# Kernel tuning notes

Measured on AMD Instinct MI355X. Metric: run time of the kernel, lower is better.

The kernel has to match this reference:

```python
import jax, jax.numpy as jnp
from jax import lax
import numpy as np

D_MODEL = 1024
BATCH = 4
SEQ = 4096
DEPTH = 1

N_MEM = 256
EPS = 1e-6
NEG = -1e30
ML_HEADS = 4
ML_DH = 128
ML_WIDTH = ML_HEADS * ML_DH
ML_CHUNK = 64
ML_CONV = 4
NSA_HEADS = 8
NSA_KV = 2
NSA_DH = 64
NSA_WIDTH = NSA_HEADS * NSA_DH
NSA_KV_WIDTH = NSA_KV * NSA_DH
CMP_LEN = 32
CMP_STRIDE = 16
CMP_HIDDEN = 256
SEL_LEN = 64
SEL_TOP = 16
WINDOW = 512
Q_BLOCK = 128
FORCE_BONUS = 1e3
XA_HEADS = 4
XA_DH = 128
XA_WIDTH = XA_HEADS * XA_DH
N_BRANCH = 3
BRANCH_WIDTH = 512
D_FF = 4 * D_MODEL
IN_SPLITS = (ML_WIDTH, ML_WIDTH, ML_WIDTH, ML_WIDTH, ML_HEADS, ML_HEADS,
             NSA_WIDTH, NSA_KV_WIDTH, NSA_KV_WIDTH, NSA_KV_WIDTH, NSA_KV_WIDTH, NSA_KV_WIDTH, NSA_KV_WIDTH,
             3 * NSA_HEADS, XA_WIDTH, N_BRANCH * D_MODEL)
D_IN = 4 * ML_WIDTH + 2 * ML_HEADS + NSA_WIDTH + 6 * NSA_KV_WIDTH + 3 * NSA_HEADS + XA_WIDTH + N_BRANCH * D_MODEL
ML_F_OFF = 4 * ML_WIDTH + ML_HEADS


def rmsnorm(x, g):
    xf = x.astype(jnp.float32)
    y = xf * lax.rsqrt(jnp.mean(xf * xf, axis=-1, keepdims=True) + EPS)
    return (y * g.astype(jnp.float32)).astype(x.dtype)


def alibi_slopes(n):
    return jnp.asarray(2.0 ** (-8.0 * np.arange(1, n + 1) / n), dtype=jnp.float32)


def causal_dwconv(x, w):
    K = w.shape[0]
    T = x.shape[1]
    xp = jnp.pad(x, ((0, 0), (K - 1, 0), (0, 0)))
    y = xp[:, K - 1:K - 1 + T] * w[0]
    for j in range(1, K):
        y = y + xp[:, K - 1 - j:K - 1 - j + T] * w[j]
    return y


def mlstm_chunkwise(q, k, v, i_pre, f_pre):
    f32 = jnp.float32
    B, T, H, Dh = q.shape
    L = ML_CHUNK
    NC = T // L
    def chunks(a):
        return a.astype(f32).reshape(B, NC, L, H, Dh).transpose(0, 3, 1, 2, 4)
    qc, kc, vc = chunks(q), chunks(k) * (Dh ** -0.5), chunks(v)
    li = i_pre.astype(f32).reshape(B, NC, L, H).transpose(0, 3, 1, 2)
    lf = jax.nn.log_sigmoid(f_pre.astype(f32)).reshape(B, NC, L, H).transpose(0, 3, 1, 2)
    b = jnp.cumsum(lf, axis=-1)
    g = b[..., -1]
    causal = np.tril(np.ones((L, L), dtype=bool))
    logD = jnp.where(causal, b[..., :, None] - b[..., None, :] + li[..., None, :], -jnp.inf)
    w_end = g[..., None] - b + li
    m_loc = jnp.max(w_end, axis=-1)
    e = jnp.exp(w_end - m_loc[..., None])
    A = jnp.einsum('bhcs,bhcsk,bhcsv->bhckv', e, kc, vc)
    nA = jnp.einsum('bhcs,bhcsk->bhck', e, kc)

    def step(carry, xs):
        C, n, m = carry
        g_c, m_c, A_c, nA_c = xs
        m_new = jnp.maximum(g_c + m, m_c)
        a = jnp.exp(g_c + m - m_new)
        bb = jnp.exp(m_c - m_new)
        C_new = a[..., None, None] * C + bb[..., None, None] * A_c
        n_new = a[..., None] * n + bb[..., None] * nA_c
        return (C_new, n_new, m_new), (C, n, m)

    init = (jnp.zeros((B, H, Dh, Dh), f32), jnp.zeros((B, H, Dh), f32), jnp.zeros((B, H), f32))
    xs = (jnp.moveaxis(g, 2, 0), jnp.moveaxis(m_loc, 2, 0), jnp.moveaxis(A, 2, 0), jnp.moveaxis(nA, 2, 0))
    _, (C_prev, n_prev, m_prev) = lax.scan(step, init, xs)
    C_prev = jnp.moveaxis(C_prev, 0, 2)
    n_prev = jnp.moveaxis(n_prev, 0, 2)
    m_prev = jnp.moveaxis(m_prev, 0, 2)
    inter_log = b + m_prev[..., None]
    m_t = jnp.maximum(inter_log, jnp.max(logD, axis=-1))
    S = jnp.einsum('bhctd,bhcsd->bhcts', qc, kc) * jnp.exp(logD - m_t[..., None])
    sc = jnp.exp(inter_log - m_t)
    num = jnp.einsum('bhcts,bhcsv->bhctv', S, vc) + sc[..., None] * jnp.einsum('bhctk,bhckv->bhctv', qc, C_prev)
    den = jnp.sum(S, axis=-1) + sc * jnp.einsum('bhctk,bhck->bhct', qc, n_prev)
    h = num / jnp.maximum(jnp.abs(den), jnp.exp(-m_t))[..., None]
    return h.transpose(0, 2, 3, 1, 4).reshape(B, T, H, Dh)


def compress_blocks(kv, pe, w1, w2):
    B, T, G, dh = kv.shape
    nb = (T - CMP_LEN) // CMP_STRIDE + 1
    idx = np.arange(nb)[:, None] * CMP_STRIDE + np.arange(CMP_LEN)[None, :]
    blk = kv[:, idx] + pe[:, None, :]
    blk = blk.transpose(0, 1, 3, 2, 4).reshape(B, nb, G, CMP_LEN * dh)
    return jax.nn.gelu(blk @ w1) @ w2


def nsa_attention(q, kc, vc, ks, vs, kw, vw, gates):
    f32 = jnp.float32
    B, T, H, dh = q.shape
    G = kc.shape[2]
    R = H // G
    nbc = kc.shape[1]
    nbs = T // SEL_LEN
    topn = min(SEL_TOP, nbs)
    scale = dh ** -0.5
    slopes = alibi_slopes(H).reshape(G, R)
    cmp_end = jnp.asarray(np.arange(nbc) * CMP_STRIDE + CMP_LEN - 1, jnp.int32)
    cs = np.arange(nbc) * CMP_STRIDE
    js = np.arange(nbs) * SEL_LEN
    overlap = jnp.asarray(((cs[:, None] < js[None, :] + SEL_LEN) & (cs[:, None] + CMP_LEN > js[None, :])).astype(np.float32))
    qg = q.astype(f32).reshape(B, T, G, R, dh)
    gg = gates.astype(f32).reshape(B, T, G, R, 3)
    kc = kc.astype(f32)
    vc = vc.astype(f32)
    ks_blk = ks.astype(f32).reshape(B, nbs, SEL_LEN, G, dh).transpose(0, 3, 1, 2, 4)
    vs_blk = vs.astype(f32).reshape(B, nbs, SEL_LEN, G, dh).transpose(0, 3, 1, 2, 4)
    kw_pad = jnp.pad(kw.astype(f32), ((0, 0), (WINDOW, 0), (0, 0), (0, 0)))
    vw_pad = jnp.pad(vw.astype(f32), ((0, 0), (WINDOW, 0), (0, 0), (0, 0)))
    b_ix = jnp.arange(B)[:, None, None, None]
    g_ix = jnp.arange(G)[None, None, :, None]
    blk_ids = jnp.arange(nbs)

    def one_block(c):
        t0 = c * Q_BLOCK
        qb = lax.dynamic_slice_in_dim(qg, t0, Q_BLOCK, axis=1) * scale
        gb = lax.dynamic_slice_in_dim(gg, t0, Q_BLOCK, axis=1)
        tpos = t0 + jnp.arange(Q_BLOCK)
        dist_c = tpos[:, None] - cmp_end[None, :]
        s_c = jnp.einsum('bqgrd,bngd->bqgrn', qb, kc) - slopes[:, :, None] * dist_c[:, None, None, :]
        ok_c = (dist_c >= 0)[:, None, None, :]
        p_c = jax.nn.softmax(jnp.where(ok_c, s_c, NEG), axis=-1) * ok_c
        o_c = jnp.einsum('bqgrn,bngd->bqgrd', p_c, vc)
        imp = jnp.einsum('bqgrn,nj->bqgj', p_c, overlap)
        cur = tpos // SEL_LEN
        sel_ok = (blk_ids[None, :] <= cur[:, None])[:, None, :]
        forced = ((blk_ids[None, :] == 0) | (blk_ids[None, :] == cur[:, None]) | (blk_ids[None, :] == cur[:, None] - 1))[:, None, :]
        score = jnp.where(sel_ok, imp + jnp.where(forced, FORCE_BONUS, 0.0), NEG)
        _, idx = lax.top_k(score, topn)
        k_sel = ks_blk[b_ix, g_ix, idx].reshape(B, Q_BLOCK, G, topn * SEL_LEN, dh)
        v_sel = vs_blk[b_ix, g_ix, idx].reshape(B, Q_BLOCK, G, topn * SEL_LEN, dh)
        kpos = (idx[..., None] * SEL_LEN + jnp.arange(SEL_LEN)).reshape(B, Q_BLOCK, G, topn * SEL_LEN)
        dist_s = tpos[None, :, None, None] - kpos
        s_s = jnp.einsum('bqgrd,bqgkd->bqgrk', qb, k_sel) - slopes[None, None, :, :, None] * dist_s[:, :, :, None, :]
        ok_s = (dist_s >= 0)[:, :, :, None, :]
        p_s = jax.nn.softmax(jnp.where(ok_s, s_s, NEG), axis=-1)
        o_s = jnp.einsum('bqgrk,bqgkd->bqgrd', p_s, v_sel)
        k_win = lax.dynamic_slice_in_dim(kw_pad, t0, Q_BLOCK + WINDOW, axis=1)
        v_win = lax.dynamic_slice_in_dim(vw_pad, t0, Q_BLOCK + WINDOW, axis=1)
        wpos = t0 - WINDOW + jnp.arange(Q_BLOCK + WINDOW)
        dist_w = tpos[:, None] - wpos[None, :]
        ok_w = ((dist_w >= 0) & (dist_w < WINDOW) & (wpos[None, :] >= 0))[:, None, None, :]
        s_w = jnp.einsum('bqgrd,bkgd->bqgrk', qb, k_win) - slopes[:, :, None] * dist_w[:, None, None, :]
        p_w = jax.nn.softmax(jnp.where(ok_w, s_w, NEG), axis=-1)
        o_w = jnp.einsum('bqgrk,bkgd->bqgrd', p_w, v_win)
        return gb[..., 0:1] * o_c + gb[..., 1:2] * o_s + gb[..., 2:3] * o_w

    out = lax.map(one_block, jnp.arange(T // Q_BLOCK))
    return jnp.moveaxis(out, 0, 1).reshape(B, T, H * dh)


def memory_cross_attention(q, mem_n, w_mem_kv):
    f32 = jnp.float32
    B, T, _ = q.shape
    M = mem_n.shape[1]
    kv = mem_n @ w_mem_kv
    mk, mv = jnp.split(kv, 2, axis=-1)
    qh = q.astype(f32).reshape(B, T, XA_HEADS, XA_DH) * (XA_DH ** -0.5)
    mk = mk.astype(f32).reshape(B, M, XA_HEADS, XA_DH)
    mv = mv.astype(f32).reshape(B, M, XA_HEADS, XA_DH)
    p = jax.nn.softmax(jnp.einsum('bthd,bmhd->bhtm', qh, mk), axis=-1)
    return jnp.einsum('bhtm,bmhd->bthd', p, mv).reshape(B, T, XA_WIDTH)


def hybrid_layer(h, mem, g_mix, w_in, b_in, ml_conv, ml_norm_g, cmp_pe, cmp_w1, cmp_w2,
                 g_mem, w_mem_kv, w_branch, w_out, g_ffn, w_ff1, w_ff2):
    f32 = jnp.float32
    B, T, _ = h.shape
    dt = h.dtype
    u = rmsnorm(h, g_mix)
    proj = u @ w_in + b_in
    splits = [int(s) for s in np.cumsum(IN_SPLITS)[:-1]]
    (ml_q, ml_k, ml_v, ml_o, ml_i, ml_f, ns_q, ns_kc, ns_vc, ns_ks, ns_vs, ns_kw, ns_vw,
     ns_g, xa_q, mg) = jnp.split(proj, splits, axis=-1)
    qk = jax.nn.silu(causal_dwconv(jnp.concatenate([ml_q, ml_k], axis=-1), ml_conv))
    mq, mk = jnp.split(qk, 2, axis=-1)
    hml = mlstm_chunkwise(mq.reshape(B, T, ML_HEADS, ML_DH), mk.reshape(B, T, ML_HEADS, ML_DH),
                          ml_v.reshape(B, T, ML_HEADS, ML_DH), ml_i, ml_f)
    hml = (hml * lax.rsqrt(jnp.mean(hml * hml, axis=-1, keepdims=True) + EPS)).reshape(B, T, ML_WIDTH)
    y_ml = (jax.nn.sigmoid(ml_o.astype(f32)) * hml * ml_norm_g.astype(f32)).astype(dt)
    kc = compress_blocks(ns_kc.reshape(B, T, NSA_KV, NSA_DH), cmp_pe[0], cmp_w1[0], cmp_w2[0])
    vc = compress_blocks(ns_vc.reshape(B, T, NSA_KV, NSA_DH), cmp_pe[1], cmp_w1[1], cmp_w2[1])
    y_nsa = nsa_attention(ns_q.reshape(B, T, NSA_HEADS, NSA_DH), kc, vc,
                          ns_ks.reshape(B, T, NSA_KV, NSA_DH), ns_vs.reshape(B, T, NSA_KV, NSA_DH),
                          ns_kw.reshape(B, T, NSA_KV, NSA_DH), ns_vw.reshape(B, T, NSA_KV, NSA_DH),
                          jax.nn.sigmoid(ns_g)).astype(dt)
    y_xa = memory_cross_attention(xa_q, rmsnorm(mem, g_mem), w_mem_kv).astype(dt)
    ys = jnp.stack([y_ml, y_nsa, y_xa], axis=2)
    ups = jnp.einsum('btjc,jcd->btjd', ys, w_branch)
    gates = jax.nn.sigmoid(mg.reshape(B, T, N_BRANCH, D_MODEL))
    merged = jnp.sum(gates * ups, axis=2)
    h = h + merged @ w_out
    a = rmsnorm(h, g_ffn) @ w_ff1
    return h + jnp.square(jax.nn.relu(a)) @ w_ff2


def setup_inputs(seed: int = 0) -> dict:
    key = jax.random.key(seed)
# ... rest of the reference not shown
```

## Files before the change

kernel.hip:

```cpp
#include <hip/hip_runtime.h>
#include <hip/hip_cooperative_groups.h>
#include <cstdio>
namespace cg = cooperative_groups;
#include <stdint.h>

typedef unsigned short bf16_t;
__device__ __forceinline__ float bf2f(bf16_t v) { return __uint_as_float(((unsigned)v) << 16); }
__device__ __forceinline__ bf16_t f2bf(float f) { unsigned u = __float_as_uint(f); return (bf16_t)((u + 0x7fffu + ((u >> 16) & 1u)) >> 16); }

constexpr int NB = 4, T = 4096, M = NB * T, D = 1024, DIN = 6944, FF = 4096;
constexpr float EPS = 1e-6f;
constexpr int C_MLI = 2048, C_NSG = 3336, C_MG = 3872;
constexpr int P_MLQ = 0, P_MLK = 512, P_MLV = 1024, P_MLO = 1536, P_NSQ = 2048, P_KC = 2560, P_VC = 2688, P_KS = 2816, P_VS = 2944, P_KW = 3072, P_VW = 3200, P_XAQ = 3328, PW = 3840;
constexpr size_t MiB = 1u << 20;
constexpr size_t WS_U = 40 * MiB;
constexpr size_t WS_P = 72 * MiB;
constexpr size_t WS_Y = 200 * MiB;
constexpr size_t WS_S32 = 248 * MiB;
constexpr size_t WS_MEMKV = 250 * MiB;
constexpr size_t WS_KC = 252 * MiB;
constexpr size_t WS_VC = 252 * MiB + 512 * 1024;
constexpr size_t WS_NA = 253 * MiB;
constexpr size_t WS_G = 253 * MiB + 512 * 1024;
constexpr size_t WS_MLOC = 253 * MiB + 512 * 1024 + 4096;
// ... 596 lines not shown
#pragma unroll 1
    for (int tile = 0; tile < 4; ++tile) {
        const NLAS char* Kb = lds + l_k(tile); const NLAS char* Vb = lds + l_v(tile);
        f32x4 s[4];
        { bf16x8 a[4][4];
#pragma unroll
          for (int kb = 0; kb < 4; ++kb)
#pragma unroll
              for (int ks = 0; ks < 4; ++ks) a[kb][ks] = *(const NLAS bf16x8*)(Kb + (kb * 16 + i) * RS + 16 * g + 64 * ks);
#pragma unroll
          for (int kb = 0; kb < 4; ++kb) s[kb] = mfma16(a[kb][0], qf[0], (f32x4){0.f, 0.f, 0.f, 0.f});
#pragma unroll
          for (int ks = 1; ks < 4; ++ks)
#pragma unroll
              for (int kb = 0; kb < 4; ++kb) s[kb] = mfma16(a[kb][ks], qf[ks], s[kb]); }
        float mt = -INFINITY;
#pragma unroll
        for (int kb = 0; kb < 4; ++kb)
#pragma unroll
            for (int r = 0; r < 4; ++r) { const float v = s[kb][r] * scale2; s[kb][r] = v; mt = fmaxf(mt, v); }
        mt = fmaxf(mt, __shfl_xor(mt, 16)); mt = fmaxf(mt, __shfl_xor(mt, 32));
        const float mn = fmaxf(mx, mt), alpha = __builtin_amdgcn_exp2f(mx - mn); float sum = 0.f;
#pragma unroll
        for (int kb = 0; kb < 4; ++kb)
#pragma unroll
            for (int r = 0; r < 4; ++r) { const float p = __builtin_amdgcn_exp2f(s[kb][r] - mn); s[kb][r] = p; sum += p; }
        l = l * alpha + sum; mx = mn;
#pragma unroll
        for (int db = 0; db < 8; ++db) o[db] = o[db] * alpha;
        const NLAS char* vb = Vb + (4 * g + (i >> 2)) * RS + (i & 3) * 8;
#pragma unroll
        for (int kk = 0; kk < 2; ++kk) {
            u32x4 pw; pw.x = pkbf(s[2 * kk][0], s[2 * kk][1]); pw.y = pkbf(s[2 * kk][2], s[2 * kk][3]); pw.z = pkbf(s[2 * kk + 1][0], s[2 * kk + 1][1]); pw.w = pkbf(s[2 * kk + 1][2], s[2 * kk + 1][3]);
            const bf16x8 pf = __builtin_bit_cast(bf16x8, pw);
            s16x4 lo[8], hi[8];
#pragma unroll
            for (int db = 0; db < 8; ++db) { const NLAS char* vp = vb + (2 * kk) * 16 * RS + db * 32; lo[db] = vtr(vp); hi[db] = vtr(vp + 16 * RS); }
#pragma unroll
            for (int db = 0; db < 8; ++db) o[db] = mfma16((bf16x8){lo[db][0], lo[db][1], lo[db][2], lo[db][3], hi[db][0], hi[db][1], hi[db][2], hi[db][3]}, pf, o[db]);
        }
    }
    l += __shfl_xor(l, 16); l += __shfl_xor(l, 32);
    const float inv = 1.f / l;
    bf16_t* yo = Yxa + m * 512 + h * 128 + 4 * g;
#pragma unroll
    for (int db = 0; db < 8; ++db) { u32x2 v; v.x = pkbf(o[db][0] * inv, o[db][1] * inv); v.y = pkbf(o[db][2] * inv, o[db][3] * inv); *(u32x2*)(yo + db * 16) = v; }
    __syncthreads();
}
__device__ __forceinline__ void memkv_tile(const bf16_t* MEMN, const bf16_t* Wmkv, bf16_t* MEMKV, int tile) {
    const int tid = threadIdx.x, lane = tid & 63, w = __builtin_amdgcn_readfirstlane(tid >> 6), i = lane & 15, g = lane >> 4;
    const int r0 = (tile >> 4) * 64 + (w >> 1) * 16, c0 = (tile & 15) * 64 + (w & 1) * 32;
    const bf16_t* ap = MEMN + (size_t)(r0 + i) * 1024 + 8 * g; const bf16_t* bp = Wmkv + (size_t)(c0 + i) * 1024 + 8 * g;
    f32x4 acc0 = (f32x4){0.f, 0.f, 0.f, 0.f}, acc1 = acc0;
#pragma unroll 1
    for (int k0 = 0; k0 < 32; k0 += 8) { bf16x8 a[8], b0[8], b1[8];
#pragma unroll
        for (int kk = 0; kk < 8; ++kk) { a[kk] = *(const bf16x8*)(ap + 32 * (k0 + kk)); b0[kk] = *(const bf16x8*)(bp + 32 * (k0 + kk)); b1[kk] = *(const bf16x8*)(bp + 16 * 1024 + 32 * (k0 + kk)); }
#pragma unroll
        for (int kk = 0; kk < 8; ++kk) { acc0 = mfma16(a[kk], b0[kk], acc0); acc1 = mfma16(a[kk], b1[kk], acc1); } }
#pragma unroll
    for (int r = 0; r < 4; ++r) { bf16_t* o = MEMKV + (size_t)(r0 + 4 * g + r) * 1024 + c0 + i; o[0] = f2bf(acc0[r]); o[16] = f2bf(acc1[r]); }
}
__device__ __forceinline__ void phase(NLAS char* lds, const bf16_t* P, const bf16_t* MEMKV, bf16_t* Yxa) {
#pragma unroll 1
    for (int u = blockIdx.x; u < 512; u += gridDim.x) unit(lds, P, MEMKV, Yxa, u >> 7, (u >> 5) & 3, u & 31);
}
}

namespace ml {
using nsa::bf16x8; using nsa::s16x4; using nsa::f32x4; using nsa::u32x4; using nsa::u32x2; using nsa::vtr; using nsa::mfma16; using nsa::pkbf;
constexpr int RS = 272, TB = 64 * RS, RSS = 144;
constexpr float KSCALE = 0.08838834764831845f;
__device__ __forceinline__ float scan_add(float v, int lane) {
#pragma unroll
    for (int o = 1; o < 64; o <<= 1) { const float u = __shfl_up(v, o); if (lane >= o) v += u; }
    return v; }
__device__ __forceinline__ float scan_max(float v, int lane) {
#pragma unroll
    for (int o = 1; o < 64; o <<= 1) { const float u = __shfl_up(v, o); if (lane >= o) v = fmaxf(v, u); }
    return v; }
__device__ __forceinline__ bf16x8 trpair(const NLAS char* p, int hi_off) { const s16x4 lo = vtr(p), hi = vtr(p + hi_off); return (bf16x8){lo[0], lo[1], lo[2], lo[3], hi[0], hi[1], hi[2], hi[3]}; }
__device__ __forceinline__ void load_conv(NLAS char* dst, const bf16_t* P, const float* cw, int colP, int cwc, size_t m0, int tseq0, int tid) {
    const int s = tid >> 3, c16 = (tid & 7) * 16;
#pragma unroll
    for (int half = 0; half < 2; ++half) { const int c = c16 + half * 8; float acc[8];
#pragma unroll
        for (int e = 0; e < 8; ++e) acc[e] = 0.f;
#pragma unroll
        for (int j = 0; j < 4; ++j) { if (tseq0 + s - j >= 0) { const u32x4 raw = *(const u32x4*)(P + (m0 + s - j) * PW + colP + c);
            const f32x4 w0 = *(const f32x4*)(cw + j * 1024 + cwc + c), w1 = *(const f32x4*)(cw + j * 1024 + cwc + c + 4);
            acc[0] += w0[0] * pg8::bflo(raw.x); acc[1] += w0[1] * pg8::bfhi(raw.x); acc[2] += w0[2] * pg8::bflo(raw.y); acc[3] += w0[3] * pg8::bfhi(raw.y);
            acc[4] += w1[0] * pg8::bflo(raw.z); acc[5] += w1[1] * pg8::bfhi(raw.z); acc[6] += w1[2] * pg8::bflo(raw.w); acc[7] += w1[3] * pg8::bfhi(raw.w); } }
#pragma unroll
        for (int e = 0; e < 8; ++e) acc[e] = acc[e] * __builtin_amdgcn_rcpf(1.f + __expf(-acc[e]));
        u32x4 o; o.x = pkbf(acc[0], acc[1]); o.y = pkbf(acc[2], acc[3]); o.z = pkbf(acc[4], acc[5]); o.w = pkbf(acc[6], acc[7]);
        *(NLAS u32x4*)(dst + s * RS + c * 2) = o; }
}
__device__ __forceinline__ void m1_unit(NLAS char* lds, const bf16_t* P, const float* cw, const float* S32, bf16_t* Abuf, float* NA, float* Gc, float* Mloc, int ci) {
    constexpr int L_K = 0, L_EV = TB, L_E = 2 * TB;
    const int tid = threadIdx.x, lane = tid & 63, w = __builtin_amdgcn_readfirstlane(tid >> 6), i = lane & 15, g = lane >> 4;
    const int c = ci & 63, bh = ci >> 6, h = bh & 3, b = bh >> 2; const size_t m0 = (size_t)b * T + c * 64;
    NLAS float* eS = (NLAS float*)(lds + L_E);
    if (w == 0) { const float fpre = S32[(m0 + lane) * 32 + 4 + h], ipre = S32[(m0 + lane) * 32 + h];
        const float bcs = scan_add(logsig(fpre), lane), gtot = __shfl(bcs, 63), wend = gtot - bcs + ipre, mloc = wave_max(wend);
        eS[lane] = __expf(wend - mloc) * KSCALE; if (lane == 0) { Gc[ci] = gtot; Mloc[ci] = mloc; } }
    load_conv(lds + L_K, P, cw, P_MLK + h * 128, 512 + h * 128, m0, c * 64, tid);
    __syncthreads();
    { const int s = tid >> 3, c16 = (tid & 7) * 16; const float es = eS[s]; const bf16_t* vp = P + (m0 + s) * PW + P_MLV + h * 128 + c16;
#pragma unroll
      for (int half = 0; half < 2; ++half) { const u32x4 raw = *(const u32x4*)(vp + half * 8); u32x4 o;
          o.x = pkbf(pg8::bflo(raw.x) * es, pg8::bfhi(raw.x) * es); o.y = pkbf(pg8::bflo(raw.y) * es, pg8::bfhi(raw.y) * es);
          o.z = pkbf(pg8::bflo(raw.z) * es, pg8::bfhi(raw.z) * es); o.w = pkbf(pg8::bflo(raw.w) * es, pg8::bfhi(raw.w) * es);
          *(NLAS u32x4*)(lds + L_EV + s * RS + (c16 + half * 8) * 2) = o; } }
    __syncthreads();
    f32x4 acc[8];
#pragma unroll
    for (int vb = 0; vb < 8; ++vb) acc[vb] = (f32x4){0.f, 0.f, 0.f, 0.f};
    const int rowoff = (4 * g + (i >> 2)) * RS + (i & 3) * 8;
#pragma unroll
    for (int kk = 0; kk < 2; ++kk) { const bf16x8 kf = trpair(lds + L_K + kk * 32 * RS + rowoff + w * 32, 16 * RS);
#pragma unroll
        for (int vb = 0; vb < 8; ++vb) acc[vb] = mfma16(trpair(lds + L_EV + kk * 32 * RS + rowoff + vb * 32, 16 * RS), kf, acc[vb]); }
    bf16_t* ap = Abuf + ((size_t)ci * 128 + w * 16 + i) * 128 + 4 * g;
#pragma unroll
    for (int vb = 0; vb < 8; ++vb) { u32x2 pk; pk.x = pkbf(acc[vb][0], acc[vb][1]); pk.y = pkbf(acc[vb][2], acc[vb][3]); *(u32x2*)(ap + vb * 16) = pk; }
    { const int k = tid >> 2, part = tid & 3; float n = 0.f;
#pragma unroll
      for (int s = 0; s < 16; ++s) n += eS[part * 16 + s] * bf2f(*(const NLAS bf16_t*)(lds + L_K + (part * 16 + s) * RS + k * 2));
      n += __shfl_xor(n, 1); n += __shfl_xor(n, 2); if (part == 0) NA[(size_t)ci * 128 + k] = n; }
    __syncthreads();
}
__device__ __forceinline__ void m2_items(bf16_t* Abuf, float* NA, const float* Gc, const float* Mloc, float* Mprev) {
    for (int it = blockIdx.x * blockDim.x + threadIdx.x; it < 16 * 128 * 64; it += gridDim.x * blockDim.x) {
        const int bh = it >> 13, kv2 = it & 8191, k = kv2 >> 6, v2 = kv2 & 63;
        float C0 = 0.f, C1 = 0.f, n = 0.f, m = 0.f;
        unsigned* base = (unsigned*)(Abuf + ((size_t)(bh * 64) * 128 + k) * 128 + v2 * 2);
#pragma unroll 1
        for (int c0 = 0; c0 < 64; c0 += 16) { unsigned A[16];
#pragma unroll
            for (int u = 0; u < 16; ++u) A[u] = base[(size_t)(c0 + u) * 8192];
#pragma unroll
            for (int u = 0; u < 16; ++u) { const int ci = bh * 64 + c0 + u; const float gg = Gc[ci], ml = Mloc[ci];
                const float mn = fmaxf(gg + m, ml), a = __expf(gg + m - mn), bb = __expf(ml - mn);
                base[(size_t)(c0 + u) * 8192] = pkbf(C0, C1); C0 = C0 * a + pg8::bflo(A[u]) * bb; C1 = C1 * a + pg8::bfhi(A[u]) * bb;
                if (v2 == 0) { const float nA = NA[(size_t)ci * 128 + k]; NA[(size_t)ci * 128 + k] = n; n = a * n + bb * nA; }
                if (kv2 == 0) Mprev[ci] = m;
                m = mn; } }
    }
}
__device__ __forceinline__ void m3_unit(NLAS char* lds, const bf16_t* P, const float* cw, const float* S32, const bf16_t* Cprev, const float* Nprev, const float* Mprev, const float* normg, bf16_t* Yml, int ci) {
    constexpr int L_Q = 0, L_K = TB, L_V = 2 * TB, L_C = 3 * TB, L_S = 5 * TB, L_F = L_S + 64 * RSS;
    const int tid = threadIdx.x, lane = tid & 63, w = __builtin_amdgcn_readfirstlane(tid >> 6), i = lane & 15, g = lane >> 4;
    const int c = ci & 63, bh = ci >> 6, h = bh & 3, b = bh >> 2; const size_t m0 = (size_t)b * T + c * 64;
    bf16_t ov[4][4]; float ng[4];
    { const int tb_ = w >> 1, vb0_ = (w & 1) * 4;
#pragma unroll
      for (int vb = 0; vb < 4; ++vb) { ng[vb] = normg[h * 128 + (vb0_ + vb) * 16 + i];
#pragma unroll
          for (int r = 0; r < 4; ++r) ov[vb][r] = P[(m0 + tb_ * 16 + 4 * g + r) * PW + P_MLO + h * 128 + (vb0_ + vb) * 16 + i]; } }
    NLAS float* F = (NLAS float*)(lds + L_F);
    NLAS float* rowf = F; NLAS float* colf = F + 64; NLAS float* scv = F + 128; NLAS float* emt = F + 192; NLAS float* qn = F + 256; NLAS float* nprev = F + 320; NLAS float* denp = F + 448; NLAS float* ssq = F + 576;
    if (w == 0) { const float fpre = S32[(m0 + lane) * 32 + 4 + h], ipre = S32[(m0 + lane) * 32 + h], mprev = Mprev[ci];
        const float bcs = scan_add(logsig(fpre), lane), u = ipre - bcs, pm = scan_max(u, lane), mt = bcs + fmaxf(mprev, pm);
        rowf[lane] = bcs - mt; colf[lane] = u; scv[lane] = __expf(bcs + mprev - mt); emt[lane] = __expf(-mt); }
    else if (w <= 2) nprev[tid - 64] = Nprev[(size_t)ci * 128 + tid - 64];
    load_conv(lds + L_Q, P, cw, P_MLQ + h * 128, h * 128, m0, c * 64, tid);
    load_conv(lds + L_K, P, cw, P_MLK + h * 128, 512 + h * 128, m0, c * 64, tid);
    { const int s = tid >> 3, c16 = (tid & 7) * 16; const bf16_t* vp = P + (m0 + s) * PW + P_MLV + h * 128 + c16;
      *(NLAS u32x4*)(lds + L_V + s * RS + c16 * 2) = *(const u32x4*)vp; *(NLAS u32x4*)(lds + L_V + s * RS + c16 * 2 + 16) = *(const u32x4*)(vp + 8); }
    { const int k = tid >> 2, v0 = (tid & 3) * 32; const bf16_t* cp = Cprev + ((size_t)ci * 128 + k) * 128 + v0;
#pragma unroll
      for (int q8 = 0; q8 < 4; ++q8) *(NLAS u32x4*)(lds + L_C + k * RS + (v0 + q8 * 8) * 2) = *(const u32x4*)(cp + q8 * 8); }
    __syncthreads();
    { const int tq = tid >> 3, part = tid & 7; const u32x4 q0 = *(const NLAS u32x4*)(lds + L_Q + tq * RS + part * 32), q1 = *(const NLAS u32x4*)(lds + L_Q + tq * RS + part * 32 + 16);
      const NLAS f32x4* np = (const NLAS f32x4*)(nprev + part * 16); const f32x4 n0 = np[0], n1 = np[1], n2 = np[2], n3 = np[3];
      float a = pg8::bflo(q0.x) * n0[0] + pg8::bfhi(q0.x) * n0[1] + pg8::bflo(q0.y) * n0[2] + pg8::bfhi(q0.y) * n0[3] + pg8::bflo(q0.z) * n1[0] + pg8::bfhi(q0.z) * n1[1] + pg8::bflo(q0.w) * n1[2] + pg8::bfhi(q0.w) * n1[3]
              + pg8::bflo(q1.x) * n2[0] + pg8::bfhi(q1.x) * n2[1] + pg8::bflo(q1.y) * n2[2] + pg8::bfhi(q1.y) * n2[3] + pg8::bflo(q1.z) * n3[0] + pg8::bfhi(q1.z) * n3[1] + pg8::bflo(q1.w) * n3[2] + pg8::bfhi(q1.w) * n3[3];
      a += __shfl_xor(a, 1); a += __shfl_xor(a, 2); a += __shfl_xor(a, 4); if (part == 0) qn[tq] = a; }
    const int tb = w >> 1;
    {
        float rs[4] = {0.f, 0.f, 0.f, 0.f};
#pragma unroll
        for (int sbi = 0; sbi < 2; ++sbi) { const int sb = 2 * (w & 1) + sbi; f32x4 acc = (f32x4){0.f, 0.f, 0.f, 0.f};
            if (sb <= tb) {
#pragma unroll
                for (int ks = 0; ks < 4; ++ks) acc = mfma16(*(const NLAS bf16x8*)(lds + L_Q + (tb * 16 + i) * RS + (32 * ks + 8 * g) * 2), *(const NLAS bf16x8*)(lds + L_K + (sb * 16 + i) * RS + (32 * ks + 8 * g) * 2), acc); }
            const int s = sb * 16 + i; const float cf = colf[s];
#pragma unroll
            for (int r = 0; r < 4; ++r) { const int t = tb * 16 + 4 * g + r; const float v = (s <= t) ? acc[r] * KSCALE * __expf(rowf[t] + cf) : 0.f; rs[r] += v;
                *(NLAS bf16_t*)(lds + L_S + t * RSS + s * 2) = f2bf(v); } }
#pragma unroll
        for (int r = 0; r < 4; ++r) { float x = rs[r]; x += __shfl_xor(x, 1); x += __shfl_xor(x, 2); x += __shfl_xor(x, 4); x += __shfl_xor(x, 8); if (i == 0) denp[(w & 1) * 64 + tb * 16 + 4 * g + r] = x; }
    }
    __syncthreads();
    f32x4 a1[4], a2[4];
#pragma unroll
    for (int vb = 0; vb < 4; ++vb) { a1[vb] = (f32x4){0.f, 0.f, 0.f, 0.f}; a2[vb] = (f32x4){0.f, 0.f, 0.f, 0.f}; }
    const int vb0 = (w & 1) * 4, troff = (8 * g + (i >> 2)) * RS + (i & 3) * 8;
#pragma unroll
    for (int kk = 0; kk < 2; ++kk) { if (32 * kk <= tb * 16 + 15) { const bf16x8 sf = *(const NLAS bf16x8*)(lds + L_S + (tb * 16 + i) * RSS + (32 * kk + 8 * g) * 2);
#pragma unroll
        for (int vb = 0; vb < 4; ++vb) a1[vb] = mfma16(sf, trpair(lds + L_V + kk * 32 * RS + troff + (vb0 + vb) * 32, 4 * RS), a1[vb]); } }
#pragma unroll
    for (int ks = 0; ks < 4; ++ks) { const bf16x8 qf = *(const NLAS bf16x8*)(lds + L_Q + (tb * 16 + i) * RS + (32 * ks + 8 * g) * 2);
#pragma unroll
        for (int vb = 0; vb < 4; ++vb) a2[vb] = mfma16(qf, trpair(lds + L_C + ks * 32 * RS + troff + (vb0 + vb) * 32, 4 * RS), a2[vb]); }
    float hv[4][4], sq[4] = {0.f, 0.f, 0.f, 0.f};
#pragma unroll
    for (int r = 0; r < 4; ++r) { const int t = tb * 16 + 4 * g + r; const float sc = scv[t]; const float den = denp[t] + denp[64 + t] + sc * qn[t]; const float hd = 1.f / fmaxf(fabsf(den), emt[t]);
#pragma unroll
        for (int vb = 0; vb < 4; ++vb) { const float x = (a1[vb][r] + sc * a2[vb][r]) * hd; hv[vb][r] = x; sq[r] += x * x; } }
#pragma unroll
    for (int r = 0; r < 4; ++r) { float x = sq[r]; x += __shfl_xor(x, 1); x += __shfl_xor(x, 2); x += __shfl_xor(x, 4); x += __shfl_xor(x, 8); if (i == 0) ssq[(w & 1) * 64 + tb * 16 + 4 * g + r] = x; }
    __syncthreads();
#pragma unroll
    for (int r = 0; r < 4; ++r) { const int t = tb * 16 + 4 * g + r; const float rinv = rsqrtf((ssq[t] + ssq[64 + t]) * (1.f / 128.f) + EPS);
#pragma unroll
        for (int vb = 0; vb < 4; ++vb) { const int v = (vb0 + vb) * 16 + i; const float o = bf2f(ov[vb][r]);
            Yml[(m0 + t) * 512 + h * 128 + v] = f2bf(__builtin_amdgcn_rcpf(1.f + __expf(-o)) * hv[vb][r] * rinv * ng[vb]); } }
    __syncthreads();
}
}

namespace cmpr {
using nsa::bf16x8; using nsa::f32x4; using nsa::u32x4; using nsa::mfma16; using nsa::pkbf;
constexpr int RSX = 144, L_X = 0, L_PE = 272 * RSX  , L_H = L_PE + 8192, RSH = 528;
__device__ __forceinline__ void unit(NLAS char* lds, const bf16_t* P, const float* pe, const bf16_t* W1t, const bf16_t* W2t, bf16_t* KC, bf16_t* VC, int u) {
    const int tid = threadIdx.x, lane = tid & 63, w = __builtin_amdgcn_readfirstlane(tid >> 6), i = lane & 15, g = lane >> 4;
    const int nt = u & 15, gq = (u >> 4) & 1, b = (u >> 5) & 3, kv = u >> 7;
    const int pcol = (kv ? P_VC : P_KC) + gq * 64, tok0 = 256 * nt;
    for (int ch = tid; ch < 272 * 8; ch += 512) { const int row = ch >> 3, c8 = (ch & 7) * 8, tok = tok0 + row;
        u32x4 v = (u32x4){0u, 0u, 0u, 0u}; if (tok < T) v = *(const u32x4*)(P + ((size_t)b * T + tok) * PW + pcol + c8);
        *(NLAS u32x4*)(lds + L_X + row * RSX + c8 * 2) = v; }
    for (int e = tid; e < 2048; e += 512) ((NLAS float*)(lds + L_PE))[e] = pe[kv * 2048 + e];
    __syncthreads();
    f32x4 acc[2]; acc[0] = (f32x4){0.f, 0.f, 0.f, 0.f}; acc[1] = acc[0];
    const bf16_t* wb = W1t + ((size_t)kv * 256 + 32 * w + i) * 2048 + 8 * g;
#define CMPR_LOAD(dst, k0_) { _Pragma("unroll") for (int kk = 0; kk < 8; ++kk) { dst[kk][0] = *(const bf16x8*)(wb + 32 * ((k0_) + kk)); dst[kk][1] = *(const bf16x8*)(wb + 16 * 2048 + 32 * ((k0_) + kk)); } }
#define CMPR_COMP(src, k0_) { _Pragma("unroll") for (int kk = 0; kk < 8; ++kk) { const int ks = (k0_) + kk, l = ks >> 1, dh = ks & 1; \
            const u32x4 raw = *(const NLAS u32x4*)(lds + L_X + (16 * i + l) * RSX + dh * 64 + 16 * g); \
            const NLAS float* pp = (const NLAS float*)(lds + L_PE) + l * 64 + dh * 32 + 8 * g; const f32x4 p0 = *(const NLAS f32x4*)pp, p1 = *(const NLAS f32x4*)(pp + 4); \
            u32x4 a; a.x = pkbf(pg8::bflo(raw.x) + p0[0], pg8::bfhi(raw.x) + p0[1]); a.y = pkbf(pg8::bflo(raw.y) + p0[2], pg8::bfhi(raw.y) + p0[3]); \
            a.z = pkbf(pg8::bflo(raw.z) + p1[0], pg8::bfhi(raw.z) + p1[1]); a.w = pkbf(pg8::bflo(raw.w) + p1[2], pg8::bfhi(raw.w) + p1[3]); \
            const bf16x8 af = __builtin_bit_cast(bf16x8, a); \
            acc[0] = mfma16(af, src[kk][0], acc[0]); acc[1] = mfma16(af, src[kk][1], acc[1]); } }
    { bf16x8 bA[8][2], bB[8][2];
      CMPR_LOAD(bA, 0)
#pragma unroll 1
      for (int k0 = 0; k0 < 64; k0 += 16) { CMPR_LOAD(bB, k0 + 8) CMPR_COMP(bA, k0) if (k0 + 16 < 64) CMPR_LOAD(bA, k0 + 16) CMPR_COMP(bB, k0 + 8) } }
#undef CMPR_LOAD
#undef CMPR_COMP
#pragma unroll
    for (int cb = 0; cb < 2; ++cb)
#pragma unroll
        for (int r = 0; r < 4; ++r) { const float x = acc[cb][r], uu = 0.7978845608028654f * (x + 0.044715f * x * x * x); const float gl = x * __builtin_amdgcn_rcpf(1.f + __expf(-2.f * uu));
            *(NLAS bf16_t*)(lds + L_H + (4 * g + r) * RSH + (32 * w + cb * 16 + i) * 2) = f2bf(gl); }
    __syncthreads();
    if (w < 4) { f32x4 o = (f32x4){0.f, 0.f, 0.f, 0.f}; const bf16_t* w2 = W2t + ((size_t)kv * 64 + 16 * w + i) * 256 + 8 * g;
#pragma unroll
        for (int ks = 0; ks < 8; ++ks) o = mfma16(*(const NLAS bf16x8*)(lds + L_H + i * RSH + (32 * ks + 8 * g) * 2), *(const bf16x8*)(w2 + 32 * ks), o);
        bf16_t* dst = (kv ? VC : KC);
#pragma unroll
        for (int r = 0; r < 4; ++r) dst[((size_t)(b * 256 + 16 * nt + 4 * g + r) * 2 + gq) * 64 + 16 * w + i] = f2bf(o[r]); }
    __syncthreads();
}
}

#define LAS __attribute__((address_space(3)))
constexpr int NTHREADS = 512, LDS_BYTES = 147456;
constexpr size_t WS_WIN = 1 * MiB, WS_WG = 9 * MiB, WS_WBR = 15 * MiB, WS_WOUT = 18 * MiB, WS_WFF1 = 20 * MiB, WS_WFF2 = 28 * MiB, WS_WMKV = 36 * MiB, WS_WC1 = 38 * MiB;
constexpr size_t WS_BIASP = 253 * MiB + 768 * 1024, WS_XCH = 254 * MiB;
#define XB_TMO      128
#define XB_XCNT(j)  (256  + 64 * (j))
#define XB_XSUB(j)  (1280 + 64 * (j))
#define XB_XGEN(j)  (2304 + 64 * (j))
#define XB_TOP      3328
#define XB_TOPGEN   3392
#define XCD_BAR_WORDS 3456
#define XB_SPIN_CAP (1u << 18)

__device__ __forceinline__ unsigned xb_ld(unsigned* p)              { return __hip_atomic_load(p, __ATOMIC_RELAXED, __HIP_MEMORY_SCOPE_AGENT); }
__device__ __forceinline__ unsigned xb_add(unsigned* p, unsigned v) { return __hip_atomic_fetch_add(p, v, __ATOMIC_RELAXED, __HIP_MEMORY_SCOPE_AGENT); }
__device__ __forceinline__ unsigned xb_xcc_id() { return (unsigned)__builtin_amdgcn_s_getreg((3 << 11) | 20) & 0xFu; }
#define XB_SPIN(cond, bar) do { unsigned _sp = 0; while (cond) { __builtin_amdgcn_s_sleep(1); \
    if ((++_sp & 255u) == 0u) { if (xb_ld(&(bar)[XB_TMO])) break; if (_sp > XB_SPIN_CAP) { atomicAdd(&(bar)[XB_TMO], 1u); break; } } } } while (0)

struct XcdBarrier {
    unsigned* bar; unsigned x;
    volatile LAS unsigned* st;
};

__device__ __forceinline__ XcdBarrier xcd_barrier_post(unsigned* bar, volatile LAS unsigned* st) {
    XcdBarrier b; b.bar = bar; b.x = xb_xcc_id(); b.st = st;
    if (threadIdx.x == 0) (void)xb_add(&bar[XB_XCNT(b.x)], 1u);
    return b;
}
__device__ __forceinline__ void xcd_barrier_complete(unsigned* bar, unsigned x, unsigned& nloc, unsigned& nx) {
    const unsigned G = gridDim.x * gridDim.y * gridDim.z;
    unsigned sum, cnt, mine, sp = 0u;
    for (;;) {
        sum = 0u; cnt = 0u; mine = 0u;
#pragma unroll
// ... 211 lines not shown
```

Baseline: 1.010 ms.

## Stage mLSTM conv inputs through LDS and coalesce output gate and Y stores

The mLSTM chunk units now issue all global loads (raw q/k rows with the 3-row halo, v, o, Cprev, conv weights) up front into registers. They then store these to LDS and compute the causal depthwise conv from LDS, instead of doing four strided global loads per output row. The output gate values and the final Y tile are now moved through LDS, so the global reads and writes are 16-byte coalesced rather than scattered 2-byte accesses. This costs extra LDS space, extra barriers and more register pressure.

```diff
diff --git a/kernel.hip b/kernel.hip
--- a/kernel.hip
+++ b/kernel.hip
@@ -702,33 +702,69 @@
 __device__ __forceinline__ bf16x8 trpair(const NLAS char* p, int hi_off) { const s16x4 lo = vtr(p), hi = vtr(p + hi_off); return (bf16x8){lo[0], lo[1], lo[2], lo[3], hi[0], hi[1], hi[2], hi[3]}; }
 __device__ __forceinline__ void load_conv(NLAS char* dst, const bf16_t* P, const float* cw, int colP, int cwc, size_t m0, int tseq0, int tid) {
     const int s = tid >> 3, c16 = (tid & 7) * 16;
+    u32x4 raw[2][4]; f32x4 wv[2][4][2];
+#pragma unroll
+    for (int half = 0; half < 2; ++half) { const int c = c16 + half * 8;
+#pragma unroll
+        for (int j = 0; j < 4; ++j) { const bool ok = (tseq0 + s - j >= 0); const size_t row = m0 + s - (ok ? j : 0);
+            raw[half][j] = *(const u32x4*)(P + row * PW + colP + c);
+            const f32x4 w0 = *(const f32x4*)(cw + j * 1024 + cwc + c), w1 = *(const f32x4*)(cw + j * 1024 + cwc + c + 4); const f32x4 z = (f32x4){0.f, 0.f, 0.f, 0.f};
+            wv[half][j][0] = ok ? w0 : z; wv[half][j][1] = ok ? w1 : z; } }
 #pragma unroll
     for (int half = 0; half < 2; ++half) { const int c = c16 + half * 8; float acc[8];
 #pragma unroll
         for (int e = 0; e < 8; ++e) acc[e] = 0.f;
 #pragma unroll
-        for (int j = 0; j < 4; ++j) { if (tseq0 + s - j >= 0) { const u32x4 raw = *(const u32x4*)(P + (m0 + s - j) * PW + colP + c);
-            const f32x4 w0 = *(const f32x4*)(cw + j * 1024 + cwc + c), w1 = *(const f32x4*)(cw + j * 1024 + cwc + c + 4);
-            acc[0] += w0[0] * pg8::bflo(raw.x); acc[1] += w0[1] * pg8::bfhi(raw.x); acc[2] += w0[2] * pg8::bflo(raw.y); acc[3] += w0[3] * pg8::bfhi(raw.y);
-            acc[4] += w1[0] * pg8::bflo(raw.z); acc[5] += w1[1] * pg8::bfhi(raw.z); acc[6] += w1[2] * pg8::bflo(raw.w); acc[7] += w1[3] * pg8::bfhi(raw.w); } }
+        for (int j = 0; j < 4; ++j) { const u32x4 r4 = raw[half][j]; const f32x4 w0 = wv[half][j][0], w1 = wv[half][j][1];
+            acc[0] += w0[0] * pg8::bflo(r4.x); acc[1] += w0[1] * pg8::bfhi(r4.x); acc[2] += w0[2] * pg8::bflo(r4.y); acc[3] += w0[3] * pg8::bfhi(r4.y);
+            acc[4] += w1[0] * pg8::bflo(r4.z); acc[5] += w1[1] * pg8::bfhi(r4.z); acc[6] += w1[2] * pg8::bflo(r4.w); acc[7] += w1[3] * pg8::bfhi(r4.w); }
 #pragma unroll
         for (int e = 0; e < 8; ++e) acc[e] = acc[e] * __builtin_amdgcn_rcpf(1.f + __expf(-acc[e]));
         u32x4 o; o.x = pkbf(acc[0], acc[1]); o.y = pkbf(acc[2], acc[3]); o.z = pkbf(acc[4], acc[5]); o.w = pkbf(acc[6], acc[7]);
         *(NLAS u32x4*)(dst + s * RS + c * 2) = o; }
 }
+struct RawT { u32x4 v[3]; };
+__device__ __forceinline__ void raw_issue(RawT& r, const bf16_t* P, int colP, size_t m0, int tseq0, int tid) {
+#pragma unroll
+    for (int it = 0; it < 3; ++it) { int idx = tid + 512 * it; idx = idx < 1072 ? idx : 1071; const int row = idx >> 4, c = (idx & 15) * 8; const bool ok = (tseq0 + row - 3 >= 0);
+        const u32x4 v = *(const u32x4*)(P + (ok ? m0 + row - 3 : m0) * PW + colP + c); r.v[it] = ok ? v : (u32x4){0u, 0u, 0u, 0u}; }
+}
+__device__ __forceinline__ void raw_store(NLAS char* dst, const RawT& r, int tid) {
+#pragma unroll
+    for (int it = 0; it < 3; ++it) { int idx = tid + 512 * it; idx = idx < 1072 ? idx : 1071; *(NLAS u32x4*)(dst + (idx >> 4) * RS + (idx & 15) * 16) = r.v[it]; }
+}
+__device__ __forceinline__ void conv_from_lds(NLAS char* dst, const NLAS char* raw, const NLAS float* wl, int tid) {
+    const int s = tid >> 3, c16 = (tid & 7) * 16;
+#pragma unroll
+    for (int half = 0; half < 2; ++half) { const int c = c16 + half * 8; float acc[8];
+#pragma unroll
+        for (int e = 0; e < 8; ++e) acc[e] = 0.f;
+#pragma unroll
+        for (int j = 0; j < 4; ++j) { const u32x4 r4 = *(const NLAS u32x4*)(raw + (s + 3 - j) * RS + c * 2); const f32x4 w0 = *(const NLAS f32x4*)(wl + j * 128 + c), w1 = *(const NLAS f32x4*)(wl + j * 128 + c + 4);
+            acc[0] += w0[0] * pg8::bflo(r4.x); acc[1] += w0[1] * pg8::bfhi(r4.x); acc[2] += w0[2] * pg8::bflo(r4.y); acc[3] += w0[3] * pg8::bfhi(r4.y);
+            acc[4] += w1[0] * pg8::bflo(r4.z); acc[5] += w1[1] * pg8::bfhi(r4.z); acc[6] += w1[2] * pg8::bflo(r4.w); acc[7] += w1[3] * pg8::bfhi(r4.w); }
+#pragma unroll
+        for (int e = 0; e < 8; ++e) acc[e] = acc[e] * __builtin_amdgcn_rcpf(1.f + __expf(-acc[e]));
+        u32x4 o; o.x = pkbf(acc[0], acc[1]); o.y = pkbf(acc[2], acc[3]); o.z = pkbf(acc[4], acc[5]); o.w = pkbf(acc[6], acc[7]);
+        *(NLAS u32x4*)(dst + s * RS + c * 2) = o; }
+}
 __device__ __forceinline__ void m1_unit(NLAS char* lds, const bf16_t* P, const float* cw, const float* S32, bf16_t* Abuf, float* NA, float* Gc, float* Mloc, int ci) {
-    constexpr int L_K = 0, L_EV = TB, L_E = 2 * TB;
+    constexpr int L_K = 0, L_EV = TB, L_E = 2 * TB, L_RK = 2 * TB + 1024, L_W = L_RK + 67 * RS;
     const int tid = threadIdx.x, lane = tid & 63, w = __builtin_amdgcn_readfirstlane(tid >> 6), i = lane & 15, g = lane >> 4;
     const int c = ci & 63, bh = ci >> 6, h = bh & 3, b = bh >> 2; const size_t m0 = (size_t)b * T + c * 64;
     NLAS float* eS = (NLAS float*)(lds + L_E);
+    RawT rk; raw_issue(rk, P, P_MLK + h * 128, m0, c * 64, tid);
+    u32x4 vraw[2]; { const bf16_t* vp = P + (m0 + (tid >> 3)) * PW + P_MLV + h * 128 + (tid & 7) * 16; vraw[0] = *(const u32x4*)vp; vraw[1] = *(const u32x4*)(vp + 8); }
+    f32x4 wreg = (f32x4){0.f, 0.f, 0.f, 0.f}; if (tid < 128) wreg = *(const f32x4*)(cw + (tid >> 5) * 1024 + 512 + h * 128 + (tid & 31) * 4);
     if (w == 0) { const float fpre = S32[(m0 + lane) * 32 + 4 + h], ipre = S32[(m0 + lane) * 32 + h];
         const float bcs = scan_add(logsig(fpre), lane), gtot = __shfl(bcs, 63), wend = gtot - bcs + ipre, mloc = wave_max(wend);
         eS[lane] = __expf(wend - mloc) * KSCALE; if (lane == 0) { Gc[ci] = gtot; Mloc[ci] = mloc; } }
-    load_conv(lds + L_K, P, cw, P_MLK + h * 128, 512 + h * 128, m0, c * 64, tid);
-    __syncthreads();
-    { const int s = tid >> 3, c16 = (tid & 7) * 16; const float es = eS[s]; const bf16_t* vp = P + (m0 + s) * PW + P_MLV + h * 128 + c16;
-#pragma unroll
-      for (int half = 0; half < 2; ++half) { const u32x4 raw = *(const u32x4*)(vp + half * 8); u32x4 o;
+    raw_store(lds + L_RK, rk, tid); if (tid < 128) *(NLAS f32x4*)(lds + L_W + ((tid >> 5) * 128 + (tid & 31) * 4) * 4) = wreg;
+    __syncthreads();
+    conv_from_lds(lds + L_K, lds + L_RK, (const NLAS float*)(lds + L_W), tid);
+    { const int s = tid >> 3, c16 = (tid & 7) * 16; const float es = eS[s];
+#pragma unroll
+      for (int half = 0; half < 2; ++half) { const u32x4 raw = vraw[half]; u32x4 o;
           o.x = pkbf(pg8::bflo(raw.x) * es, pg8::bfhi(raw.x) * es); o.y = pkbf(pg8::bflo(raw.y) * es, pg8::bfhi(raw.y) * es);
           o.z = pkbf(pg8::bflo(raw.z) * es, pg8::bfhi(raw.z) * es); o.w = pkbf(pg8::bflo(raw.w) * es, pg8::bfhi(raw.w) * es);
           *(NLAS u32x4*)(lds + L_EV + s * RS + (c16 + half * 8) * 2) = o; } }
@@ -769,29 +805,38 @@
     }
 }
 __device__ __forceinline__ void m3_unit(NLAS char* lds, const bf16_t* P, const float* cw, const float* S32, const bf16_t* Cprev, const float* Nprev, const float* Mprev, const float* normg, bf16_t* Yml, int ci) {
-    constexpr int L_Q = 0, L_K = TB, L_V = 2 * TB, L_C = 3 * TB, L_S = 5 * TB, L_F = L_S + 64 * RSS;
+    constexpr int L_Q = 0, L_K = TB, L_V = 2 * TB, L_C = 3 * TB, L_S = 5 * TB, L_F = L_S + 64 * RSS, L_RQ = L_F + 4096, L_RK = L_RQ + 67 * RS, L_W = L_RK + 67 * RS;
+    static_assert(L_W + 4096 <= 147392 - 64, "m3 LDS map");
     const int tid = threadIdx.x, lane = tid & 63, w = __builtin_amdgcn_readfirstlane(tid >> 6), i = lane & 15, g = lane >> 4;
     const int c = ci & 63, bh = ci >> 6, h = bh & 3, b = bh >> 2; const size_t m0 = (size_t)b * T + c * 64;
-    bf16_t ov[4][4]; float ng[4];
-    { const int tb_ = w >> 1, vb0_ = (w & 1) * 4;
-#pragma unroll
-      for (int vb = 0; vb < 4; ++vb) { ng[vb] = normg[h * 128 + (vb0_ + vb) * 16 + i];
-#pragma unroll
-          for (int r = 0; r < 4; ++r) ov[vb][r] = P[(m0 + tb_ * 16 + 4 * g + r) * PW + P_MLO + h * 128 + (vb0_ + vb) * 16 + i]; } }
+    const int srow = tid >> 3, c16 = (tid & 7) * 16;
+    RawT rq, rk; raw_issue(rq, P, P_MLQ + h * 128, m0, c * 64, tid); raw_issue(rk, P, P_MLK + h * 128, m0, c * 64, tid);
+    u32x4 vr[2], orw[2], cr[4];
+    { const bf16_t* vp = P + (m0 + srow) * PW + P_MLV + h * 128 + c16; vr[0] = *(const u32x4*)vp; vr[1] = *(const u32x4*)(vp + 8);
+      const bf16_t* op = P + (m0 + srow) * PW + P_MLO + h * 128 + c16; orw[0] = *(const u32x4*)op; orw[1] = *(const u32x4*)(op + 8);
+      const bf16_t* cp = Cprev + ((size_t)ci * 128 + (tid >> 2)) * 128 + (tid & 3) * 32;
+#pragma unroll
+      for (int q8 = 0; q8 < 4; ++q8) cr[q8] = *(const u32x4*)(cp + q8 * 8); }
+    f32x4 wreg = (f32x4){0.f, 0.f, 0.f, 0.f}; if (tid < 256) wreg = *(const f32x4*)(cw + ((tid & 127) >> 5) * 1024 + (tid >> 7) * 512 + h * 128 + (tid & 31) * 4);
+    float ng[4];
+#pragma unroll
+    for (int vb = 0; vb < 4; ++vb) ng[vb] = normg[h * 128 + ((w & 1) * 4 + vb) * 16 + i];
     NLAS float* F = (NLAS float*)(lds + L_F);
     NLAS float* rowf = F; NLAS float* colf = F + 64; NLAS float* scv = F + 128; NLAS float* emt = F + 192; NLAS float* qn = F + 256; NLAS float* nprev = F + 320; NLAS float* denp = F + 448; NLAS float* ssq = F + 576;
     if (w == 0) { const float fpre = S32[(m0 + lane) * 32 + 4 + h], ipre = S32[(m0 + lane) * 32 + h], mprev = Mprev[ci];
         const float bcs = scan_add(logsig(fpre), lane), u = ipre - bcs, pm = scan_max(u, lane), mt = bcs + fmaxf(mprev, pm);
         rowf[lane] = bcs - mt; colf[lane] = u; scv[lane] = __expf(bcs + mprev - mt); emt[lane] = __expf(-mt); }
     else if (w <= 2) nprev[tid - 64] = Nprev[(size_t)ci * 128 + tid - 64];
-    load_conv(lds + L_Q, P, cw, P_MLQ + h * 128, h * 128, m0, c * 64, tid);
-    load_conv(lds + L_K, P, cw, P_MLK + h * 128, 512 + h * 128, m0, c * 64, tid);
-    { const int s = tid >> 3, c16 = (tid & 7) * 16; const bf16_t* vp = P + (m0 + s) * PW + P_MLV + h * 128 + c16;
-      *(NLAS u32x4*)(lds + L_V + s * RS + c16 * 2) = *(const u32x4*)vp; *(NLAS u32x4*)(lds + L_V + s * RS + c16 * 2 + 16) = *(const u32x4*)(vp + 8); }
-    { const int k = tid >> 2, v0 = (tid & 3) * 32; const bf16_t* cp = Cprev + ((size_t)ci * 128 + k) * 128 + v0;
-#pragma unroll
-      for (int q8 = 0; q8 < 4; ++q8) *(NLAS u32x4*)(lds + L_C + k * RS + (v0 + q8 * 8) * 2) = *(const u32x4*)(cp + q8 * 8); }
-    __syncthreads();
+    raw_store(lds + L_RQ, rq, tid); raw_store(lds + L_RK, rk, tid);
+    if (tid < 256) *(NLAS f32x4*)(lds + L_W + ((tid >> 7) * 512 + ((tid & 127) >> 5) * 128 + (tid & 31) * 4) * 4) = wreg;
+    *(NLAS u32x4*)(lds + L_V + srow * RS + c16 * 2) = vr[0]; *(NLAS u32x4*)(lds + L_V + srow * RS + c16 * 2 + 16) = vr[1];
+#pragma unroll
+    for (int q8 = 0; q8 < 4; ++q8) *(NLAS u32x4*)(lds + L_C + (tid >> 2) * RS + ((tid & 3) * 32 + q8 * 8) * 2) = cr[q8];
+    __syncthreads();
+    conv_from_lds(lds + L_Q, lds + L_RQ, (const NLAS float*)(lds + L_W), tid);
+    conv_from_lds(lds + L_K, lds + L_RK, (const NLAS float*)(lds + L_W) + 512, tid);
+    __syncthreads();
+    *(NLAS u32x4*)(lds + L_RQ + srow * RS + c16 * 2) = orw[0]; *(NLAS u32x4*)(lds + L_RQ + srow * RS + c16 * 2 + 16) = orw[1];
     { const int tq = tid >> 3, part = tid & 7; const u32x4 q0 = *(const NLAS u32x4*)(lds + L_Q + tq * RS + part * 32), q1 = *(const NLAS u32x4*)(lds + L_Q + tq * RS + part * 32 + 16);
       const NLAS f32x4* np = (const NLAS f32x4*)(nprev + part * 16); const f32x4 n0 = np[0], n1 = np[1], n2 = np[2], n3 = np[3];
       float a = pg8::bflo(q0.x) * n0[0] + pg8::bfhi(q0.x) * n0[1] + pg8::bflo(q0.y) * n0[2] + pg8::bfhi(q0.y) * n0[3] + pg8::bflo(q0.z) * n1[0] + pg8::bfhi(q0.z) * n1[1] + pg8::bflo(q0.w) * n1[2] + pg8::bfhi(q0.w) * n1[3]
@@ -805,10 +850,10 @@
             if (sb <= tb) {
 #pragma unroll
                 for (int ks = 0; ks < 4; ++ks) acc = mfma16(*(const NLAS bf16x8*)(lds + L_Q + (tb * 16 + i) * RS + (32 * ks + 8 * g) * 2), *(const NLAS bf16x8*)(lds + L_K + (sb * 16 + i) * RS + (32 * ks + 8 * g) * 2), acc); }
-            const int s = sb * 16 + i; const float cf = colf[s];
-#pragma unroll
-            for (int r = 0; r < 4; ++r) { const int t = tb * 16 + 4 * g + r; const float v = (s <= t) ? acc[r] * KSCALE * __expf(rowf[t] + cf) : 0.f; rs[r] += v;
-                *(NLAS bf16_t*)(lds + L_S + t * RSS + s * 2) = f2bf(v); } }
+            const int sx = sb * 16 + i; const float cf = colf[sx];
+#pragma unroll
+            for (int r = 0; r < 4; ++r) { const int t = tb * 16 + 4 * g + r; const float v = (sx <= t) ? acc[r] * KSCALE * __expf(rowf[t] + cf) : 0.f; rs[r] += v;
+                *(NLAS bf16_t*)(lds + L_S + t * RSS + sx * 2) = f2bf(v); } }
 #pragma unroll
         for (int r = 0; r < 4; ++r) { float x = rs[r]; x += __shfl_xor(x, 1); x += __shfl_xor(x, 2); x += __shfl_xor(x, 4); x += __shfl_xor(x, 8); if (i == 0) denp[(w & 1) * 64 + tb * 16 + 4 * g + r] = x; }
     }
@@ -836,8 +881,10 @@
 #pragma unroll
     for (int r = 0; r < 4; ++r) { const int t = tb * 16 + 4 * g + r; const float rinv = rsqrtf((ssq[t] + ssq[64 + t]) * (1.f / 128.f) + EPS);
 #pragma unroll
-        for (int vb = 0; vb < 4; ++vb) { const int v = (vb0 + vb) * 16 + i; const float o = bf2f(ov[vb][r]);
-            Yml[(m0 + t) * 512 + h * 128 + v] = f2bf(__builtin_amdgcn_rcpf(1.f + __expf(-o)) * hv[vb][r] * rinv * ng[vb]); } }
+        for (int vb = 0; vb < 4; ++vb) { const int v = (vb0 + vb) * 16 + i; const float o = bf2f(*(const NLAS bf16_t*)(lds + L_RQ + t * RS + v * 2));
+            *(NLAS bf16_t*)(lds + L_RK + t * RS + v * 2) = f2bf(__builtin_amdgcn_rcpf(1.f + __expf(-o)) * hv[vb][r] * rinv * ng[vb]); } }
+    __syncthreads();
+    { bf16_t* yp = Yml + (m0 + srow) * 512 + h * 128 + c16; *(u32x4*)yp = *(const NLAS u32x4*)(lds + L_RK + srow * RS + c16 * 2); *(u32x4*)(yp + 8) = *(const NLAS u32x4*)(lds + L_RK + srow * RS + c16 * 2 + 16); }
     __syncthreads();
 }
 }
```

Measured after the change: 1.000 ms. About the same (-1.0%).
